# Kernel tuning notes

Measured on AMD Instinct MI355X. Metric: run time of the kernel, lower is better.

Reference implementation:

```python
import math
import jax, jax.numpy as jnp
from jax import lax

D_MODEL = 2048
BATCH = 4
SEQ = 2048
DEPTH = 2

D_FF = 256 * ((8 * D_MODEL // 3 + 255) // 256)
HEAD_DIM = 128
A_HEADS = D_MODEL // (2 * HEAD_DIM)
A_WIDTH = A_HEADS * HEAD_DIM
MOBA_BLOCK = 256
MOBA_TOPK = 3
MOBA_QUERY_BLOCK = 64
ROPE_THETA = 10000.0
G_GROUPS = A_HEADS
G_DIM = HEAD_DIM
G_WIDTH = G_GROUPS * G_DIM
GMLP_CHUNK = 128
AB_IN = 3 * A_WIDTH + 2 * G_WIDTH
AB_MIX = A_WIDTH + G_WIDTH
DN_QK_HEADS = D_MODEL // 128
DN_V_HEADS = 2 * DN_QK_HEADS
DN_HEAD_DIM = 128
DN_QK_WIDTH = DN_QK_HEADS * DN_HEAD_DIM
DN_V_WIDTH = DN_V_HEADS * DN_HEAD_DIM
DN_CONV_DIM = 2 * DN_QK_WIDTH + DN_V_WIDTH
DN_IN = DN_CONV_DIM + DN_V_WIDTH + 2 * DN_V_HEADS
DN_CONV = 4
DN_CHUNK = 64
DEEPNORM_ALPHA = (2 * DEPTH) ** 0.25
DEEPNORM_BETA = (8 * DEPTH) ** -0.25
LN_EPS = 1e-5
RMS_EPS = 1e-6
NEG_INF = -1e30


def layer_norm(x, g, b):
    xf = x.astype(jnp.float32)
    mu = jnp.mean(xf, axis=-1, keepdims=True)
    xc = xf - mu
    var = jnp.mean(xc * xc, axis=-1, keepdims=True)
    y = xc * lax.rsqrt(var + LN_EPS) * g.astype(jnp.float32) + b.astype(jnp.float32)
    return y.astype(x.dtype)


def swiglu(x, w_gate, w_up, w_down):
    return (jax.nn.silu(x @ w_gate) * (x @ w_up)) @ w_down


def rope(x):
    s, d = x.shape[2], x.shape[3]
    half = d // 2
    inv = jnp.exp(-math.log(ROPE_THETA) * jnp.arange(half, dtype=jnp.float32) * (2.0 / d))
    ang = jnp.arange(s, dtype=jnp.float32)[:, None] * inv[None, :]
    cos, sin = jnp.cos(ang), jnp.sin(ang)
    xf = x.astype(jnp.float32)
    x1, x2 = xf[..., :half], xf[..., half:]
    return jnp.concatenate([x1 * cos - x2 * sin, x2 * cos + x1 * sin], axis=-1).astype(x.dtype)


def moba_attention(q, k, v):
    b, h, s, d = q.shape
    nb = -(-s // MOBA_BLOCK)
    pad = nb * MOBA_BLOCK - s
    kp = jnp.pad(k, ((0, 0), (0, 0), (0, pad), (0, 0)))
    vp = jnp.pad(v, ((0, 0), (0, 0), (0, pad), (0, 0)))
    k_blocks = kp.reshape(b, h, nb, MOBA_BLOCK, d)
    v_blocks = vp.reshape(b, h, nb, MOBA_BLOCK, d)
    k_mean = jnp.mean(k_blocks.astype(jnp.float32), axis=3)
    gate = jnp.einsum('bhsd,bhnd->bhsn', q.astype(jnp.float32), k_mean)
    q_blk = jnp.arange(s) // MOBA_BLOCK
    past = jnp.arange(nb)[None, :] < q_blk[:, None]
    gate = jnp.where(past[None, None], gate, NEG_INF)
    n_sel = min(MOBA_TOPK, nb)
    _, sel = lax.top_k(gate, n_sel)
    sel_valid = jnp.arange(n_sel)[None, :] < q_blk[:, None]
    scale = d ** -0.5
    b_idx = jnp.arange(b)[:, None, None, None]
    h_idx = jnp.arange(h)[None, :, None, None]
    qb = MOBA_QUERY_BLOCK

    def attend_block(i):
        start = i * qb
        qi = lax.dynamic_slice_in_dim(q, start, qb, axis=2)
        si = lax.dynamic_slice_in_dim(sel, start, qb, axis=2)
        vi = lax.dynamic_slice_in_dim(sel_valid, start, qb, axis=0)
        qpos = start + jnp.arange(qb)
        kg = k_blocks[b_idx, h_idx, si]
        vg = v_blocks[b_idx, h_idx, si]
        s_sel = jnp.einsum('bhqd,bhqnkd->bhqnk', qi, kg, preferred_element_type=jnp.float32) * scale
        s_sel = jnp.where(vi[None, None, :, :, None], s_sel, NEG_INF).reshape(b, h, qb, n_sel * MOBA_BLOCK)
        own = start // MOBA_BLOCK
        k_own = lax.dynamic_index_in_dim(k_blocks, own, axis=2, keepdims=False)
        v_own = lax.dynamic_index_in_dim(v_blocks, own, axis=2, keepdims=False)
        kpos = own * MOBA_BLOCK + jnp.arange(MOBA_BLOCK)
        s_own = jnp.einsum('bhqd,bhkd->bhqk', qi, k_own, preferred_element_type=jnp.float32) * scale
        s_own = jnp.where((kpos[None, :] <= qpos[:, None])[None, None], s_own, NEG_INF)
        p = jax.nn.softmax(jnp.concatenate([s_sel, s_own], axis=-1), axis=-1).astype(v.dtype)
        p_sel = p[..., :n_sel * MOBA_BLOCK].reshape(b, h, qb, n_sel, MOBA_BLOCK)
        p_own = p[..., n_sel * MOBA_BLOCK:]
        return (jnp.einsum('bhqnk,bhqnkd->bhqd', p_sel, vg)
                + jnp.einsum('bhqk,bhkd->bhqd', p_own, v_own))

    out = lax.map(attend_block, jnp.arange(s // qb))
    return out.transpose(1, 2, 0, 3, 4).reshape(b, h, s, d)


def chunked_spatial_gating(u, v, ln_g, ln_b, w_s, b_s):
    b, s, _ = u.shape
    u = jax.nn.gelu(u).reshape(b, s, G_GROUPS, G_DIM)
    vf = jax.nn.gelu(v).astype(jnp.float32).reshape(b, s, G_GROUPS, G_DIM)
    mu = jnp.mean(vf, axis=-1, keepdims=True)
    vc = vf - mu
    var = jnp.mean(vc * vc, axis=-1, keepdims=True)
    vn = (vc * lax.rsqrt(var + LN_EPS) * ln_g.reshape(G_GROUPS, G_DIM).astype(jnp.float32)
          + ln_b.reshape(G_GROUPS, G_DIM).astype(jnp.float32)).astype(u.dtype)
    vn = vn.reshape(b, s // GMLP_CHUNK, GMLP_CHUNK, G_GROUPS, G_DIM)
    causal = jnp.tril(jnp.ones((GMLP_CHUNK, GMLP_CHUNK), dtype=bool))
    w = jnp.where(causal[None], w_s, jnp.zeros_like(w_s))
    mixed = jnp.einsum('gts,bnsgd->bntgd', w, vn) + b_s.T[None, None, :, :, None]
    return (u * mixed.reshape(b, s, G_GROUPS, G_DIM)).reshape(b, s, G_WIDTH)


def mixer_ab(x, w_in, ln_g, ln_b, w_s, b_s, w_out):
    b, s, _ = x.shape
    hcat = x @ w_in
    q = hcat[..., :A_WIDTH]
    k = hcat[..., A_WIDTH:2 * A_WIDTH]
    v = hcat[..., 2 * A_WIDTH:3 * A_WIDTH]
    gu = hcat[..., 3 * A_WIDTH:3 * A_WIDTH + G_WIDTH]
    gv = hcat[..., 3 * A_WIDTH + G_WIDTH:]
    heads = lambda t: t.reshape(b, s, A_HEADS, HEAD_DIM).transpose(0, 2, 1, 3)
    a_out = moba_attention(rope(heads(q)), rope(heads(k)), heads(v))
    a_out = a_out.transpose(0, 2, 1, 3).reshape(b, s, A_WIDTH)
    g_out = chunked_spatial_gating(gu, gv, ln_g, ln_b, w_s, b_s)
    return jnp.concatenate([a_out, g_out], axis=-1) @ w_out


def causal_conv_silu(x, w):
    kw = w.shape[0]
    s = x.shape[1]
    xp = jnp.pad(x, ((0, 0), (kw - 1, 0), (0, 0)))
    y = xp[:, 0:s] * w[0]
    for j in range(1, kw):
        y = y + xp[:, j:j + s] * w[j]
    return jax.nn.silu(y)


def gated_delta_rule(q, k, v, g, beta):
    b, s, h, dk = q.shape
    dv = v.shape[-1]
    c = DN_CHUNK
    n = s // c

    def to_chunks(t):
        t = t.reshape(b, n, c, h, *t.shape[3:])
        return jnp.swapaxes(jnp.moveaxis(t, 1, 0), 2, 3)

    q, k, v, g, beta = map(to_chunks, (q, k, v, g, beta))
    gc = jnp.cumsum(g, axis=-1)
    incl = jnp.tril(jnp.ones((c, c), dtype=bool))
    strict = jnp.tril(jnp.ones((c, c), dtype=bool), -1)
    decay = jnp.exp(jnp.where(incl, gc[..., :, None] - gc[..., None, :], -jnp.inf))
    kb = k * beta[..., None]
    vb = v * beta[..., None]
    a_low = jnp.where(strict, jnp.einsum('nbhck,nbhek->nbhce', kb, k) * decay, 0.0)
    t_sys = a_low + jnp.eye(c, dtype=a_low.dtype)
    u = lax.linalg.triangular_solve(t_sys, vb, left_side=True, lower=True, unit_diagonal=True)
    w = lax.linalg.triangular_solve(t_sys, kb * jnp.exp(gc)[..., None], left_side=True, lower=True,
                                    unit_diagonal=True)
    attn = jnp.einsum('nbhck,nbhek->nbhce', q, k) * decay
    q_dec = q * jnp.exp(gc)[..., None]
    k_dec = k * jnp.exp(gc[..., -1:] - gc)[..., None]
    g_last = jnp.exp(gc[..., -1])

    def step(state, xs):
        u_c, w_c, qd_c, a_c, kd_c, gl_c = xs
        v_new = u_c - jnp.einsum('bhck,bhkv->bhcv', w_c, state)
        o_c = jnp.einsum('bhck,bhkv->bhcv', qd_c, state) + jnp.einsum('bhce,bhev->bhcv', a_c, v_new)
        state = state * gl_c[..., None, None] + jnp.einsum('bhck,bhcv->bhkv', kd_c, v_new)
        return state, o_c

    state0 = jnp.zeros((b, h, dk, dv), jnp.float32)
    _, o = lax.scan(step, state0, (u, w, q_dec, attn, k_dec, g_last))
    o = jnp.moveaxis(jnp.swapaxes(o, 2, 3), 0, 1)
    return o.reshape(b, s, h, dv)


def mixer_dn(x, w_in, conv_w, a_log, dt_bias, norm_g, w_out):
    b, s, _ = x.shape
    hcat = x @ w_in
    off = DN_CONV_DIM + DN_V_WIDTH
    qkv = causal_conv_silu(hcat[..., :DN_CONV_DIM], conv_w)
    z = hcat[..., DN_CONV_DIM:off]
    bb = hcat[..., off:off + DN_V_HEADS]
    aa = hcat[..., off + DN_V_HEADS:]
    q = qkv[..., :DN_QK_WIDTH].reshape(b, s, DN_QK_HEADS, DN_HEAD_DIM).astype(jnp.float32)
    k = qkv[..., DN_QK_WIDTH:2 * DN_QK_WIDTH].reshape(b, s, DN_QK_HEADS, DN_HEAD_DIM).astype(jnp.float32)
    v = qkv[..., 2 * DN_QK_WIDTH:].reshape(b, s, DN_V_HEADS, DN_HEAD_DIM).astype(jnp.float32)
    q = q * lax.rsqrt(jnp.sum(q * q, axis=-1, keepdims=True) + RMS_EPS) * (DN_HEAD_DIM ** -0.5)
    k = k * lax.rsqrt(jnp.sum(k * k, axis=-1, keepdims=True) + RMS_EPS)
    rep = DN_V_HEADS // DN_QK_HEADS
    q = jnp.repeat(q, rep, axis=2)
    k = jnp.repeat(k, rep, axis=2)
    beta = jax.nn.sigmoid(bb.astype(jnp.float32))
    g = -jnp.exp(a_log.astype(jnp.float32)) * jax.nn.softplus(aa.astype(jnp.float32) + dt_bias.astype(jnp.float32))
    o = gated_delta_rule(q, k, v, g, beta)
    zf = z.reshape(b, s, DN_V_HEADS, DN_HEAD_DIM).astype(jnp.float32)
    o = (o * lax.rsqrt(jnp.mean(o * o, axis=-1, keepdims=True) + RMS_EPS)
         * norm_g.astype(jnp.float32) * jax.nn.silu(zf))
    return o.reshape(b, s, DN_V_WIDTH).astype(x.dtype) @ w_out


def setup_inputs(seed: int = 0) -> dict:
    key = jax.random.key(seed)
    ks = jax.random.split(key, 24)
    f32 = jnp.float32
    ne = (DEPTH + 1) // 2
    no = DEPTH // 2

    def nrm(k, shape, scale):
        return jax.random.normal(k, shape, f32) * scale

    dt = jnp.exp(jax.random.uniform(ks[20], (no, DN_V_HEADS), f32)
                 * (math.log(0.1) - math.log(0.001)) + math.log(0.001))
    dt = jnp.maximum(dt, 1e-4)
    return {
        'x': nrm(ks[0], (BATCH, SEQ, D_MODEL), 1.0),
        'ffn1_w_gate': nrm(ks[1], (DEPTH, D_MODEL, D_FF), D_MODEL ** -0.5),
        'ffn1_w_up': nrm(ks[2], (DEPTH, D_MODEL, D_FF), D_MODEL ** -0.5),
# ... rest of the reference not shown
```

## Files before the change

kernel.hip:

```cpp
#include <hip/hip_runtime.h>
#include <hip/hip_cooperative_groups.h>
#include <cstdio>
#include <cstdint>
namespace cg = cooperative_groups;
namespace pg8 {
#define PG8_LAS __attribute__((address_space(3)))
typedef unsigned short bf16_t;
typedef short bf16x8 __attribute__((ext_vector_type(8)));
typedef float f32x4 __attribute__((ext_vector_type(4)));
typedef unsigned u32x4 __attribute__((ext_vector_type(4)));
constexpr int BM = 256, BK = 64, HALF = 128, HTB = HALF * BK * 2  , STAGE_BYTES = 8 * HTB, NXCD = 8, WGM = 8;

__host__ __device__ __forceinline__ int lds_byte(int r, int c) { const int st = (r >> 4) * 2 + (c >> 5), rr = r & 15, cc = c & 31, ob = rr * 64 + cc * 2; return st * 1024 + (ob ^ (((ob >> 9) & 1) << 5)); }
__host__ __device__ __forceinline__ void stage_rc(int b, int& R, int& C) { const int st = b / 1024, sb = b % 1024, swz = sb ^ (((sb >> 9) & 1) << 5); R = (st >> 1) * 16 + swz / 64; C = (st & 1) * 32 + (swz % 64) / 2; }
__host__ __device__ __forceinline__ int perm32(int rho) { const int n = rho >> 4, i = rho & 15; return 8 * (i >> 2) + 4 * n + (i & 3); }

struct Unit { int pm, pn; };
struct Gemm { const bf16_t* A; const bf16_t* Bt; int M, N, K; };

struct StaticOrder {
    int nM, nN, nwg, G, c;
    __host__ __device__ void init(int M, int N, int G_, int c_) { nM = M / BM; nN = N / BM; nwg = nM * nN; G = G_; c = c_; }
    __host__ __device__ bool next(int i, Unit& u) const {
        const long L = (long)i * G + c; if (L >= nwg) return false;
// ... 484 lines not shown
#pragma unroll
        for (int j = 0; j < 19; ++j) { const int t = t0 - 3 + j; raw[j] = (u32x4){0u, 0u, 0u, 0u}; if (t >= 0) raw[j] = *(const u32x4*)(src + ((size_t)b * SEQ + t) * 4096); }
        float xa[8], xb[8], xc[8], xd[8];
        unpack8(raw[0], xa); unpack8(raw[1], xb); unpack8(raw[2], xc);
#pragma unroll
        for (int tt = 0; tt < 16; ++tt) { const size_t row = (size_t)b * SEQ + t0 + tt;
            unpack8(raw[tt + 3], xd);
            float y[8]; float ss = 0.f;
#pragma unroll
            for (int i = 0; i < 8; ++i) { y[i] = pg8::silu_f(xa[i] * w[0][i] + xb[i] * w[1][i] + xc[i] * w[2][i] + xd[i] * w[3][i]); ss += y[i] * y[i]; xa[i] = xb[i]; xb[i] = xc[i]; xc[i] = xd[i]; }
            float sc = 1.0f;
            if (hs < 32) { sc = rsqrtf(sum16(ss) + RMS_EPS) * (hs < 16 ? 0.08838834764831845f : 1.0f); }
            u32x4 o; o.x = pk2(y[0] * sc, y[1] * sc); o.y = pk2(y[2] * sc, y[3] * sc); o.z = pk2(y[4] * sc, y[5] * sc); o.w = pk2(y[6] * sc, y[7] * sc);
            bf16_t* dst = hs < 16 ? QN + row * 2048 + ch : (hs < 32 ? KN + row * 2048 + (ch - 2048) : V + row * 4096 + (ch - 4096));
            *(u32x4*)dst = o; }
    }
    for (int i = blockIdx.x * NTHREADS + threadIdx.x; i < M * 32; i += gridDim.x * NTHREADS) { const int row = i >> 5, h = i & 31;
        const float bb = BA[(size_t)row * 64 + h], aa = BA[(size_t)row * 64 + 32 + h];
        BETA[i] = 1.0f / (1.0f + expf(-bb));
        const float x = aa + dt_bias[h]; const float sp = x > 20.f ? x : log1pf(expf(x));
        G[i] = -expf(a_log[h]) * sp; }
}

constexpr int DA_KS = 0, DA_QS = 17408, DA_VBT = 34816, DA_KBGT = 53248, DA_KT = 71680, DA_AM = 90112, DA_TB = 107520, DA_GC = 116736, DA_BT = 116992, DA_EG = 117248;
DI void dna_item(const bf16_t* QN, const bf16_t* KN, const bf16_t* V, const float* G, const float* BETA,
                 bf16_t* Wimg, bf16_t* Uimg, bf16_t* Aimg, bf16_t* Qimg, bf16_t* KTimg, float* EGt, float* DKt, int item, LAS unsigned char* lds, int tid) {
    const int hv = item & 31, n = (item >> 5) & 31, b = item >> 10, hk = hv >> 1;
    const int lane = tid & 63, wave = __builtin_amdgcn_readfirstlane(tid >> 6), r32 = lane & 31, hi = lane >> 5;
    const size_t row0 = (size_t)b * SEQ + n * 64;
    const int itemk = (b * 32 + n) * 16 + hk;
    LAS bf16_t* Ks = (LAS bf16_t*)(lds + DA_KS); LAS bf16_t* Qs = (LAS bf16_t*)(lds + DA_QS);
    LAS bf16_t* vbT = (LAS bf16_t*)(lds + DA_VBT); LAS bf16_t* kbgT = (LAS bf16_t*)(lds + DA_KBGT); LAS bf16_t* kT = (LAS bf16_t*)(lds + DA_KT);
    LAS float* Am = (LAS float*)(lds + DA_AM); LAS bf16_t* Tb = (LAS bf16_t*)(lds + DA_TB);
    LAS float* gcs = (LAS float*)(lds + DA_GC); LAS float* bts = (LAS float*)(lds + DA_BT); LAS float* egs = (LAS float*)(lds + DA_EG);
    if (wave == 0) { float x = G[(row0 + lane) * 32 + hv];
#pragma unroll
        for (int o = 1; o < 64; o <<= 1) { const float t = __shfl_up(x, o); if (lane >= o) x += t; }
        gcs[lane] = x; egs[lane] = __expf(x); bts[lane] = BETA[(row0 + lane) * 32 + hv];
        const float gl = __shfl(x, 63); const int c5 = lane & 31, ti = (((lane >> 5) * 2 + ((c5 >> 2) & 1)) * 16) + (c5 & 3) + 4 * (c5 >> 3);
        EGt[(size_t)item * 64 + ti] = __expf(x); DKt[(size_t)item * 64 + ti] = __expf(gl - x); }
    __syncthreads();
#pragma unroll
    for (int i = 0; i < 2; ++i) { const int p = tid + 512 * i, e = p >> 4, c8 = (p & 15) * 8;
        const float be = bts[e], bg = be * egs[e];
        const u32x4 kr = *(const u32x4*)(KN + (row0 + e) * 2048 + hk * 128 + c8);
        *(LAS u32x4*)(Ks + e * 136 + c8) = kr;
        const u32x4 qr = *(const u32x4*)(QN + (row0 + e) * 2048 + hk * 128 + c8);
        *(LAS u32x4*)(Qs + e * 136 + c8) = qr;
        const u32x4 vr = *(const u32x4*)(V + (row0 + e) * 4096 + hv * 128 + c8);
        const unsigned kw[4] = {kr.x, kr.y, kr.z, kr.w}, vw[4] = {vr.x, vr.y, vr.z, vr.w};
#pragma unroll
        for (int j = 0; j < 4; ++j) {
            kT[(c8 + 2 * j) * 72 + e] = (bf16_t)(kw[j] & 0xffffu); kT[(c8 + 2 * j + 1) * 72 + e] = (bf16_t)(kw[j] >> 16);
            kbgT[(c8 + 2 * j) * 72 + e] = f2bf(bflo(kw[j]) * bg); kbgT[(c8 + 2 * j + 1) * 72 + e] = f2bf(bfhi(kw[j]) * bg);
            vbT[(c8 + 2 * j) * 72 + e] = f2bf(bflo(vw[j]) * be); vbT[(c8 + 2 * j + 1) * 72 + e] = f2bf(bfhi(vw[j]) * be); } }
    __syncthreads();
    if (wave < 3) { const int ct = wave == 0 ? 0 : 1, et = wave == 2 ? 1 : 0;
        f32x16 acc;
#pragma unroll
        for (int r = 0; r < 16; ++r) acc[r] = 0.f;
#pragma unroll
        for (int st = 0; st < 8; ++st) acc = MFMA32(*(const LAS bf16x8*)(Ks + (32 * ct + r32) * 136 + 16 * st + 8 * hi), *(const LAS bf16x8*)(Ks + (32 * et + r32) * 136 + 16 * st + 8 * hi), acc);
        const int e = 32 * et + r32; const float ge = gcs[e];
#pragma unroll
        for (int r = 0; r < 16; ++r) { const int c = 32 * ct + crow(r, hi); Am[c * 68 + e] = (e < c) ? bts[c] * acc[r] * __expf(gcs[c] - ge) : 0.f; }
    } else if (wave < 6) { const int w3 = wave - 3, et = w3 == 2 ? 1 : 0, ct = w3 == 0 ? 0 : 1;
        f32x16 acc;
#pragma unroll
        for (int r = 0; r < 16; ++r) acc[r] = 0.f;
#pragma unroll
        for (int st = 0; st < 8; ++st) acc = MFMA32(*(const LAS bf16x8*)(Ks + (32 * et + r32) * 136 + 16 * st + 8 * hi), *(const LAS bf16x8*)(Qs + (32 * ct + r32) * 136 + 16 * st + 8 * hi), acc);
        const int c = 32 * ct + r32; const float gcc = gcs[c];
#pragma unroll
        for (int r = 0; r < 16; ++r) { const int e = 32 * et + crow(r, hi); acc[r] = (e <= c) ? acc[r] * __expf(gcc - gcs[e]) : 0.f; }
#pragma unroll
        for (int s = 0; s < 2; ++s) *(u32x4*)(Aimg + ((((size_t)item * 4 + ct * 2 + et) * 2 + s) * 512 + lane * 8)) =
            __builtin_bit_cast(u32x4, pack8(acc[8 * s], acc[8 * s + 1], acc[8 * s + 2], acc[8 * s + 3], acc[8 * s + 4], acc[8 * s + 5], acc[8 * s + 6], acc[8 * s + 7]));
    } else if ((hv & 1) == 0) { const int t2 = tid - 384;
#pragma unroll
        for (int i = 0; i < 8; ++i) { const int p = t2 + 128 * i, ln = p & 63, s = (p >> 6) & 1, tl = p >> 7, lr = ln & 31, lh = ln >> 5;
            const int ct = tl >> 2, kt = tl & 3;
            const LAS bf16_t* src = Qs + (32 * ct + lr) * 136 + 32 * kt + 16 * s + 4 * lh;
            const u32x2 lo = *(const LAS u32x2*)src, hh = *(const LAS u32x2*)(src + 8);
            *(u32x4*)(Qimg + ((((size_t)itemk * 8 + tl) * 2 + s) * 512 + ln * 8)) = (u32x4){lo.x, lo.y, hh.x, hh.y}; }
#pragma unroll
        for (int i = 0; i < 8; ++i) { const int p = t2 + 128 * i, ln = p & 63, s = (p >> 6) & 1, tl = p >> 7, lr = ln & 31, lh = ln >> 5;
            const int kt = tl >> 1, ct = tl & 1;
            const LAS bf16_t* src = kT + (32 * kt + lr) * 72 + 32 * ct + 16 * s + 4 * lh;
            const u32x2 lo = *(const LAS u32x2*)src, hh = *(const LAS u32x2*)(src + 8);
            *(u32x4*)(KTimg + ((((size_t)itemk * 8 + tl) * 2 + s) * 512 + ln * 8)) = (u32x4){lo.x, lo.y, hh.x, hh.y}; }
    }
    __syncthreads();
    if (wave == 0) {
        float T[64]; int zoff; asm volatile("v_mov_b32 %0, 0" : "=v"(zoff));
        const LAS float* Amz = Am + zoff;
#pragma unroll
        for (int i = 0; i < 64; ++i) { float acc = (i == lane) ? 1.f : 0.f;
#pragma unroll
            for (int q = 0; q < (i + 3) / 4; ++q) { const f32x4 a4 = *(const LAS f32x4*)(Amz + i * 68 + 4 * q);
                if (4 * q + 0 < i) acc -= a4.x * T[4 * q + 0];
                if (4 * q + 1 < i) acc -= a4.y * T[4 * q + 1];
                if (4 * q + 2 < i) acc -= a4.z * T[4 * q + 2];
                if (4 * q + 3 < i) acc -= a4.w * T[4 * q + 3]; }
            T[i] = acc; Tb[i * 72 + lane] = f2bf(acc); }
    }
    __syncthreads();
    { const int ct = wave >> 2, vt = wave & 3;
        f32x16 acc;
#pragma unroll
        for (int r = 0; r < 16; ++r) acc[r] = 0.f;
        for (int es = 0; es < 2 * (ct + 1); ++es) acc = MFMA32(*(const LAS bf16x8*)(Tb + (32 * ct + r32) * 72 + 16 * es + 8 * hi), *(const LAS bf16x8*)(vbT + (32 * vt + r32) * 72 + 16 * es + 8 * hi), acc);
        bf16_t* dst = Uimg + (((size_t)item * 4 + vt) * 2 + ct) * 1024 + lane * 16;
#pragma unroll
        for (int s = 0; s < 2; ++s) *(u32x4*)(dst + 8 * s) = __builtin_bit_cast(u32x4, pack8(acc[8 * s], acc[8 * s + 1], acc[8 * s + 2], acc[8 * s + 3], acc[8 * s + 4], acc[8 * s + 5], acc[8 * s + 6], acc[8 * s + 7])); }
    { const int kt = wave >> 1, ct = wave & 1;
        f32x16 acc;
#pragma unroll
        for (int r = 0; r < 16; ++r) acc[r] = 0.f;
        for (int es = 0; es < 2 * (ct + 1); ++es) acc = MFMA32(*(const LAS bf16x8*)(kbgT + (32 * kt + r32) * 72 + 16 * es + 8 * hi), *(const LAS bf16x8*)(Tb + (32 * ct + r32) * 72 + 16 * es + 8 * hi), acc);
#pragma unroll
        for (int s = 0; s < 2; ++s) *(u32x4*)(Wimg + ((((size_t)item * 8 + ct * 4 + kt) * 2 + s) * 512 + lane * 8)) =
            __builtin_bit_cast(u32x4, pack8(-acc[8 * s], -acc[8 * s + 1], -acc[8 * s + 2], -acc[8 * s + 3], -acc[8 * s + 4], -acc[8 * s + 5], -acc[8 * s + 6], -acc[8 * s + 7])); }
    __syncthreads();
}

DI f32x16 ld_img16(const bf16_t* p) { const u32x4 a = *(const u32x4*)p, b = *(const u32x4*)(p + 8); f32x16 v;
    v[0] = bflo(a.x); v[1] = bfhi(a.x); v[2] = bflo(a.y); v[3] = bfhi(a.y); v[4] = bflo(a.z); v[5] = bfhi(a.z); v[6] = bflo(a.w); v[7] = bfhi(a.w);
    v[8] = bflo(b.x); v[9] = bfhi(b.x); v[10] = bflo(b.y); v[11] = bfhi(b.y); v[12] = bflo(b.z); v[13] = bfhi(b.z); v[14] = bflo(b.w); v[15] = bfhi(b.w); return v; }
#define PACKS(x, s) pack8((x)[8 * (s)], (x)[8 * (s) + 1], (x)[8 * (s) + 2], (x)[8 * (s) + 3], (x)[8 * (s) + 4], (x)[8 * (s) + 5], (x)[8 * (s) + 6], (x)[8 * (s) + 7])
#define LDF(p) (((const bf16x8*)(p))[lane])
#define DNB_FENCE asm volatile("" ::: "memory")
#define LD_WQ(F, kt) do { F[0] = LDF(Wp + ((0 * 4 + (kt)) * 2 + 0) * 512); F[1] = LDF(Wp + ((0 * 4 + (kt)) * 2 + 1) * 512); F[2] = LDF(Wp + ((1 * 4 + (kt)) * 2 + 0) * 512); F[3] = LDF(Wp + ((1 * 4 + (kt)) * 2 + 1) * 512); \
                          F[4] = LDF(Qp + ((0 * 4 + (kt)) * 2 + 0) * 512); F[5] = LDF(Qp + ((0 * 4 + (kt)) * 2 + 1) * 512); F[6] = LDF(Qp + ((1 * 4 + (kt)) * 2 + 0) * 512); F[7] = LDF(Qp + ((1 * 4 + (kt)) * 2 + 1) * 512); } while (0)
#define CMP_WQ(F, kt) do { const bf16x8 sb0 = PACKS(S[kt], 0), sb1 = PACKS(S[kt], 1); \
        vn[0] = MFMA32(F[0], sb0, vn[0]); vn[1] = MFMA32(F[2], sb0, vn[1]); o[0] = MFMA32(F[4], sb0, o[0]); o[1] = MFMA32(F[6], sb0, o[1]); \
        vn[0] = MFMA32(F[1], sb1, vn[0]); vn[1] = MFMA32(F[3], sb1, vn[1]); o[0] = MFMA32(F[5], sb1, o[0]); o[1] = MFMA32(F[7], sb1, o[1]); } while (0)
#define LD_KT(F, kt0) do { _Pragma("unroll") for (int q_ = 0; q_ < 8; ++q_) F[q_] = LDF(Kp + ((kt0) * 4 + q_) * 512); } while (0)
#define CMP_KT(F, kt0) do { _Pragma("unroll") for (int k_ = 0; k_ < 2; ++k_) { _Pragma("unroll") for (int r_ = 0; r_ < 16; ++r_) S[(kt0) + k_][r_] *= egl; \
        S[(kt0) + k_] = MFMA32(F[4 * k_ + 0], d00, S[(kt0) + k_]); S[(kt0) + k_] = MFMA32(F[4 * k_ + 1], d01, S[(kt0) + k_]); \
        S[(kt0) + k_] = MFMA32(F[4 * k_ + 2], d10, S[(kt0) + k_]); S[(kt0) + k_] = MFMA32(F[4 * k_ + 3], d11, S[(kt0) + k_]); } } while (0)
#define DNB_SETPTR(nn) do { const size_t item_ = ((size_t)b * 32 + (nn)) * 32 + hv, itemk_ = ((size_t)b * 32 + (nn)) * 16 + hk; \
        Wp = Wimg + item_ * 8192; Qp = Qimg + itemk_ * 8192; Kp = KTimg + itemk_ * 8192; Ap = Aimg + item_ * 4096; \
        Up = Uimg + (item_ * 4 + vs) * 2048; Ep = EG + item_ * 64; Dp = DK + item_ * 64; row0 = (size_t)b * SEQ + (nn) * 64; } while (0)
#define LD_U() do { u0 = ((const u32x4*)Up)[2 * lane]; u1 = ((const u32x4*)Up)[2 * lane + 1]; u2 = ((const u32x4*)Up)[128 + 2 * lane]; u3 = ((const u32x4*)Up)[128 + 2 * lane + 1]; } while (0)
#define DNB_CHUNK(F, nn) do { \
        { const unsigned uu0[8] = {u0.x, u0.y, u0.z, u0.w, u1.x, u1.y, u1.z, u1.w}, uu1[8] = {u2.x, u2.y, u2.z, u2.w, u3.x, u3.y, u3.z, u3.w}; \
          _Pragma("unroll") for (int q_ = 0; q_ < 8; ++q_) { vn[0][2 * q_] = bflo(uu0[q_]); vn[0][2 * q_ + 1] = bfhi(uu0[q_]); vn[1][2 * q_] = bflo(uu1[q_]); vn[1][2 * q_ + 1] = bfhi(uu1[q_]); } } \
        _Pragma("unroll") for (int ct = 0; ct < 2; ++ct) _Pragma("unroll") for (int r = 0; r < 16; ++r) o[ct][r] = 0.f; \
        CMP_WQ(F, 0); DNB_FENCE; LD_WQ(F, 1); DNB_FENCE; \
        CMP_WQ(F, 1); DNB_FENCE; LD_WQ(F, 2); DNB_FENCE; \
        CMP_WQ(F, 2); DNB_FENCE; LD_WQ(F, 3); DNB_FENCE; \
        CMP_WQ(F, 3); DNB_FENCE; \
// ... 117 lines not shown
            __builtin_amdgcn_fence(__ATOMIC_ACQUIRE, "agent");
            asm volatile("s_waitcnt vmcnt(0)" ::: "memory");
        }
    }
    __syncthreads();
}

constexpr int N_PHASES = 25;
DI void gemm_swiglu(LAS unsigned char* lds, const bf16_t* A, const bf16_t* Wt, bf16_t* H) {
    pg8::Gemm g{A, Wt, M, 2 * DFF, D}; pg8::StaticOrder S; S.init(M, 2 * DFF, (int)gridDim.x, (int)blockIdx.x);
    pg8::EpiSwiGLU E{H, DFF};
    pg8::gemm_phase<pg8::EpiSwiGLU, pg8::StaticOrder, true, true>(lds, g, S, E);
}
DI void gemm_resid(LAS unsigned char* lds, const bf16_t* A, const bf16_t* Wt, int K, const float* resid, float* out, float scale) {
    pg8::Gemm g{A, Wt, M, D, K}; pg8::StaticOrder S; S.init(M, D, (int)gridDim.x, (int)blockIdx.x);
    pg8::EpiResid E{resid, out, D, ALPHA, scale};
    pg8::gemm_phase<pg8::EpiResid, pg8::StaticOrder, true, true>(lds, g, S, E);
}
__global__ void __launch_bounds__(NTHREADS, 2) fwd_kernel(Args args) {
    extern __shared__ __attribute__((aligned(16))) unsigned char lds_raw[];
    LAS unsigned char* lds = (LAS unsigned char*)lds_raw;
    cg::grid_group grid = cg::this_grid();
    const int tid = threadIdx.x, lane = tid & 63, wave = __builtin_amdgcn_readfirstlane(tid >> 6);
    const Args* const ap = &args;
    const int lo = args.ph_lo, hi = args.ph_hi;
    { volatile LAS unsigned* st = (volatile LAS unsigned*)(lds + LDS_BYTES - 64); if (tid < 16) st[tid] = 0u; }
    __syncthreads();
    const XcdBarrier xbar = xcd_barrier_post((unsigned*)(args.ws + WS_BAR), (volatile LAS unsigned*)(lds + LDS_BYTES - 64));
#define PHASE(k) if (lo <= (k) && (k) < hi && ((k) == lo || (((k) == lo + 1) ? (grid.sync(), true) : (xcd_barrier(xbar), true))))
#define ARGS_RELOAD() unsigned char* const ws = ap->ws
#define WSP(T, off) ((T*)(ws + (off)))
    PHASE(0) { ARGS_RELOAD(); p0_prologue(*ap, lds, wave, lane); }
    PHASE(1) { ARGS_RELOAD(); gemm_swiglu(lds, WSP(bf16_t, WS_XB), WSP(bf16_t, WS_WGU1_0), WSP(bf16_t, WS_BIG)); }
    PHASE(2) { ARGS_RELOAD(); gemm_resid(lds, WSP(bf16_t, WS_BIG), WSP(bf16_t, WS_WD1_0), DFF, ap->in[0], ap->out, 0.5f); }
    PHASE(3) { ARGS_RELOAD(); ln_phase(ap->out, WSP(bf16_t, WS_XB), ap->in[7] + 0 * D, ap->in[8] + 0 * D, wave, lane); }
    PHASE(4) { ARGS_RELOAD(); pg8::Gemm g{WSP(bf16_t, WS_XB), WSP(bf16_t, WS_WABIN), M, AB_IN, D}; pg8::StaticOrder S; S.init(M, AB_IN, (int)gridDim.x, (int)blockIdx.x);
        pg8::EpiPlain E{WSP(bf16_t, WS_BIG), AB_IN};
        pg8::gemm_phase<pg8::EpiPlain, pg8::StaticOrder, true, true>(lds, g, S, E); }
    PHASE(5) { ARGS_RELOAD();
        for (int it = blockIdx.x; it < 256; it += gridDim.x)
            rope_item(WSP(bf16_t, WS_BIG), WSP(bf16_t, WS_QR), WSP(bf16_t, WS_KR), WSP(bf16_t, WS_VT), WSP(float, WS_KMEAN), it, (LAS float*)lds, tid);
        for (int it = blockIdx.x; it < 512; it += gridDim.x)
            gmlp_item(WSP(bf16_t, WS_BIG), ap->in[10], ap->in[11], ap->in[12], ap->in[13], WSP(bf16_t, WS_CAT), it, lds, wave, lane);
    }
    PHASE(6) { ARGS_RELOAD();
        for (int wg = blockIdx.x; wg < 256; wg += gridDim.x) { const int bh = wg >> 3, sub = wg & 7;
            moba_wave(WSP(bf16_t, WS_QR), WSP(bf16_t, WS_KR), WSP(bf16_t, WS_VT), WSP(float, WS_KMEAN), WSP(bf16_t, WS_CAT), bh, wave * 8 + sub, lane); }
    }
    PHASE(7) { ARGS_RELOAD(); gemm_resid(lds, WSP(bf16_t, WS_CAT), WSP(bf16_t, WS_WABOUT), D, ap->out, ap->out, 1.0f); }
    PHASE(8) { ARGS_RELOAD(); ln_phase(ap->out, WSP(bf16_t, WS_XB), ap->in[7] + 1 * D, ap->in[8] + 1 * D, wave, lane); }
    PHASE(9) { ARGS_RELOAD(); gemm_swiglu(lds, WSP(bf16_t, WS_XB), WSP(bf16_t, WS_WGU2_0), WSP(bf16_t, WS_BIG)); }
    PHASE(10) { ARGS_RELOAD(); gemm_resid(lds, WSP(bf16_t, WS_BIG), WSP(bf16_t, WS_WD2_0), DFF, ap->out, ap->out, 0.5f); }
    PHASE(11) { ARGS_RELOAD(); ln_phase(ap->out, WSP(bf16_t, WS_XB), ap->in[7] + 2 * D, ap->in[8] + 2 * D, wave, lane); }
    PHASE(12) { ARGS_RELOAD(); gemm_swiglu(lds, WSP(bf16_t, WS_XB), WSP(bf16_t, WS_WGU1_1), WSP(bf16_t, WS_BIG)); }
    PHASE(13) { ARGS_RELOAD(); gemm_resid(lds, WSP(bf16_t, WS_BIG), WSP(bf16_t, WS_WD1_1), DFF, ap->out, ap->out, 0.5f); }
    PHASE(14) { ARGS_RELOAD(); ln_phase(ap->out, WSP(bf16_t, WS_XB), ap->in[7] + 3 * D, ap->in[8] + 3 * D, wave, lane); }
    PHASE(15) { ARGS_RELOAD(); pg8::Gemm g{WSP(bf16_t, WS_XB), WSP(bf16_t, WS_WDNIN), M, DN_IN_PAD, D}; pg8::StaticOrder S; S.init(M, DN_IN_PAD, (int)gridDim.x, (int)blockIdx.x);
        pg8::EpiDnIn E{WSP(bf16_t, WS_BIG), WSP(float, WS_BA)};
        pg8::gemm_phase<pg8::EpiDnIn, pg8::StaticOrder, true, true>(lds, g, S, E); }
    PHASE(16) { ARGS_RELOAD(); dnp_phase(WSP(bf16_t, WS_BIG), WSP(bf16_t, WS_BIG) + (size_t)M * 4096, WSP(float, WS_BA), ap->in[16], ap->in[17], ap->in[18],
                          WSP(bf16_t, WS_QN), WSP(bf16_t, WS_KN), WSP(bf16_t, WS_V), WSP(float, WS_G), WSP(float, WS_BETA), wave, lane); }
    PHASE(17) { ARGS_RELOAD();
        for (int it = blockIdx.x; it < 4096; it += gridDim.x)
            dna_item(WSP(bf16_t, WS_QN), WSP(bf16_t, WS_KN), WSP(bf16_t, WS_V), WSP(float, WS_G), WSP(float, WS_BETA),
                     WSP(bf16_t, WS_WIMG), WSP(bf16_t, WS_UIMG), WSP(bf16_t, WS_AIMG), WSP(bf16_t, WS_QIMG), WSP(bf16_t, WS_KTIMG), WSP(float, WS_GC), WSP(float, WS_GC + MiB), it, lds, tid);
    }
    PHASE(18) { ARGS_RELOAD();
        if (wave < 4) for (int it = blockIdx.x; it < 128; it += gridDim.x)
            dnb_wave(WSP(bf16_t, WS_WIMG), WSP(bf16_t, WS_UIMG), WSP(bf16_t, WS_AIMG), WSP(bf16_t, WS_QIMG), WSP(bf16_t, WS_KTIMG), WSP(float, WS_GC), WSP(float, WS_GC + MiB), WSP(bf16_t, WS_OG), it, wave, lane);
    }
    PHASE(19) { ARGS_RELOAD(); dnc_phase(WSP(bf16_t, WS_OG), WSP(bf16_t, WS_BIG) + (size_t)2 * M * 4096, ap->in[19], wave, lane); }
    PHASE(20) { ARGS_RELOAD(); gemm_resid(lds, WSP(bf16_t, WS_OG), WSP(bf16_t, WS_WDNOUT), 4096, ap->out, ap->out, 1.0f); }
    PHASE(21) { ARGS_RELOAD(); ln_phase(ap->out, WSP(bf16_t, WS_XB), ap->in[7] + 4 * D, ap->in[8] + 4 * D, wave, lane); }
    PHASE(22) { ARGS_RELOAD(); gemm_swiglu(lds, WSP(bf16_t, WS_XB), WSP(bf16_t, WS_WGU2_1), WSP(bf16_t, WS_BIG)); }
    PHASE(23) { ARGS_RELOAD(); gemm_resid(lds, WSP(bf16_t, WS_BIG), WSP(bf16_t, WS_WD2_1), DFF, ap->out, ap->out, 0.5f); }
    PHASE(24) { ARGS_RELOAD(); ln_phase(ap->out, WSP(bf16_t, WS_XB), ap->in[7] + 5 * D, ap->in[8] + 5 * D, wave, lane); }
}

extern "C" void kernel_launch(void* const* d_in, const int* in_sizes, int n_in, void* d_out, int out_size, void* d_ws, size_t ws_size, hipStream_t stream) {
    static int grid = 0;
    if (grid == 0) {
        if (n_in != 21 || out_size != M * D || ws_size < WS_END) { fprintf(stderr, "kernel_launch: unexpected shapes (n_in %d out %d ws %zu)\n", n_in, out_size, ws_size); grid = -1; return; }
        int dev = 0, cus = 0, per_cu = 0;
        (void)hipGetDevice(&dev); (void)hipDeviceGetAttribute(&cus, hipDeviceAttributeMultiprocessorCount, dev);
        (void)hipFuncSetAttribute((const void*)fwd_kernel, hipFuncAttributeMaxDynamicSharedMemorySize, LDS_BYTES);
        (void)hipOccupancyMaxActiveBlocksPerMultiprocessor(&per_cu, (const void*)fwd_kernel, NTHREADS, LDS_BYTES);
        if (per_cu < 1) { fprintf(stderr, "kernel_launch: occupancy query says %d blocks/CU\n", per_cu); per_cu = 1; }
        (void)hipGetLastError();
// ... 12 lines not shown
```

Baseline: 4.029 ms.

## Restructure DeltaNet chunk prep to one item per wave with blocked triangular inverse

The per-chunk DeltaNet preparation used to run one item per 512-thread block, with several block-wide barriers and most waves idle during the 64x64 triangular solve. It now runs one item per wave, each wave using its own LDS slice. The inverse is built from two 32x32 diagonal solves (one per half-wave) plus an MFMA off-diagonal block, and K/Q fragments are loaded straight into registers. This removes the block syncs and the single-wave serial solve, in exchange for higher register and LDS pressure per wave. Kernel arguments are also read through the kernarg segment pointer, and the LDS barrier scratch area is made smaller.

Result: faster. 3.774 ms (-6.3%).

```diff
diff --git a/kernel.hip b/kernel.hip
--- a/kernel.hip
+++ b/kernel.hip
@@ -530,112 +530,158 @@
         G[i] = -expf(a_log[h]) * sp; }
 }
 
-constexpr int DA_KS = 0, DA_QS = 17408, DA_VBT = 34816, DA_KBGT = 53248, DA_KT = 71680, DA_AM = 90112, DA_TB = 107520, DA_GC = 116736, DA_BT = 116992, DA_EG = 117248;
-DI void dna_item(const bf16_t* QN, const bf16_t* KN, const bf16_t* V, const float* G, const float* BETA,
-                 bf16_t* Wimg, bf16_t* Uimg, bf16_t* Aimg, bf16_t* Qimg, bf16_t* KTimg, float* EGt, float* DKt, int item, LAS unsigned char* lds, int tid) {
-    const int hv = item & 31, n = (item >> 5) & 31, b = item >> 10, hk = hv >> 1;
-    const int lane = tid & 63, wave = __builtin_amdgcn_readfirstlane(tid >> 6), r32 = lane & 31, hi = lane >> 5;
-    const size_t row0 = (size_t)b * SEQ + n * 64;
-    const int itemk = (b * 32 + n) * 16 + hk;
-    LAS bf16_t* Ks = (LAS bf16_t*)(lds + DA_KS); LAS bf16_t* Qs = (LAS bf16_t*)(lds + DA_QS);
-    LAS bf16_t* vbT = (LAS bf16_t*)(lds + DA_VBT); LAS bf16_t* kbgT = (LAS bf16_t*)(lds + DA_KBGT); LAS bf16_t* kT = (LAS bf16_t*)(lds + DA_KT);
-    LAS float* Am = (LAS float*)(lds + DA_AM); LAS bf16_t* Tb = (LAS bf16_t*)(lds + DA_TB);
-    LAS float* gcs = (LAS float*)(lds + DA_GC); LAS float* bts = (LAS float*)(lds + DA_BT); LAS float* egs = (LAS float*)(lds + DA_EG);
-    if (wave == 0) { float x = G[(row0 + lane) * 32 + hv];
-#pragma unroll
-        for (int o = 1; o < 64; o <<= 1) { const float t = __shfl_up(x, o); if (lane >= o) x += t; }
-        gcs[lane] = x; egs[lane] = __expf(x); bts[lane] = BETA[(row0 + lane) * 32 + hv];
-        const float gl = __shfl(x, 63); const int c5 = lane & 31, ti = (((lane >> 5) * 2 + ((c5 >> 2) & 1)) * 16) + (c5 & 3) + 4 * (c5 >> 3);
-        EGt[(size_t)item * 64 + ti] = __expf(x); DKt[(size_t)item * 64 + ti] = __expf(gl - x); }
-    __syncthreads();
-#pragma unroll
-    for (int i = 0; i < 2; ++i) { const int p = tid + 512 * i, e = p >> 4, c8 = (p & 15) * 8;
-        const float be = bts[e], bg = be * egs[e];
-        const u32x4 kr = *(const u32x4*)(KN + (row0 + e) * 2048 + hk * 128 + c8);
-        *(LAS u32x4*)(Ks + e * 136 + c8) = kr;
-        const u32x4 qr = *(const u32x4*)(QN + (row0 + e) * 2048 + hk * 128 + c8);
-        *(LAS u32x4*)(Qs + e * 136 + c8) = qr;
-        const u32x4 vr = *(const u32x4*)(V + (row0 + e) * 4096 + hv * 128 + c8);
-        const unsigned kw[4] = {kr.x, kr.y, kr.z, kr.w}, vw[4] = {vr.x, vr.y, vr.z, vr.w};
-#pragma unroll
-        for (int j = 0; j < 4; ++j) {
-            kT[(c8 + 2 * j) * 72 + e] = (bf16_t)(kw[j] & 0xffffu); kT[(c8 + 2 * j + 1) * 72 + e] = (bf16_t)(kw[j] >> 16);
-            kbgT[(c8 + 2 * j) * 72 + e] = f2bf(bflo(kw[j]) * bg); kbgT[(c8 + 2 * j + 1) * 72 + e] = f2bf(bfhi(kw[j]) * bg);
-            vbT[(c8 + 2 * j) * 72 + e] = f2bf(bflo(vw[j]) * be); vbT[(c8 + 2 * j + 1) * 72 + e] = f2bf(bfhi(vw[j]) * be); } }
-    __syncthreads();
-    if (wave < 3) { const int ct = wave == 0 ? 0 : 1, et = wave == 2 ? 1 : 0;
+#define PACKS(x, s) pack8((x)[8 * (s)], (x)[8 * (s) + 1], (x)[8 * (s) + 2], (x)[8 * (s) + 3], (x)[8 * (s) + 4], (x)[8 * (s) + 5], (x)[8 * (s) + 6], (x)[8 * (s) + 7])
+constexpr int DW_STRIDE = 18432;
+constexpr int DW_A00 = 0, DW_A11 = 4608, DW_A10 = 9216, DW_TT0 = 11776, DW_T11 = 14336, DW_GC = 16896, DW_BT = 17152;
+constexpr int DW_TB = 0, DW_X = 9216, DW_X2 = 13824;
+#define LDSW() asm volatile("s_waitcnt lgkmcnt(0)" ::: "memory")
+DI void dna_wave(const bf16_t* QN, const bf16_t* KN, const bf16_t* V, const float* G, const float* BETA,
+                 bf16_t* Wimg, bf16_t* Uimg, bf16_t* Aimg, bf16_t* Qimg, bf16_t* KTimg, float* EGt, float* DKt, int item, LAS unsigned char* wl, int lane) {
+    asm volatile("" : "+v"(lane));
+    const int hv = item & 31, n = (item >> 5) & 31, b = item >> 10, hk = hv >> 1, r32 = lane & 31, hi = lane >> 5;
+    int itemv = item; asm volatile("" : "+v"(itemv));
+    const size_t row0 = (size_t)(itemv >> 10) * SEQ + ((itemv >> 5) & 31) * 64;
+    const int itemk = ((itemv >> 10) * 32 + ((itemv >> 5) & 31)) * 16 + ((itemv & 31) >> 1);
+    LAS float* A00 = (LAS float*)(wl + DW_A00); LAS float* A11 = (LAS float*)(wl + DW_A11);
+    LAS bf16_t* A10b = (LAS bf16_t*)(wl + DW_A10); LAS bf16_t* TT0 = (LAS bf16_t*)(wl + DW_TT0); LAS bf16_t* T11 = (LAS bf16_t*)(wl + DW_T11);
+    LAS float* gcs = (LAS float*)(wl + DW_GC); LAS float* bts = (LAS float*)(wl + DW_BT);
+    float gx = G[(row0 + lane) * 32 + hv];
+#pragma unroll
+    for (int o = 1; o < 64; o <<= 1) { const float t = __shfl_up(gx, o); if (lane >= o) gx += t; }
+    const float mybeta = BETA[(row0 + lane) * 32 + hv], myeg = __expf(gx);
+    gcs[lane] = gx; bts[lane] = mybeta;
+    { const float gl = __shfl(gx, 63); const int c5 = lane & 31, ti = (((lane >> 5) * 2 + ((c5 >> 2) & 1)) * 16) + (c5 & 3) + 4 * (c5 >> 3);
+      EGt[(size_t)itemv * 64 + ti] = myeg; DKt[(size_t)itemv * 64 + ti] = __expf(gl - gx); }
+    bf16x8 kf[2][8], qf[2][8];
+    { const bf16_t* kp = KN + (row0 + r32) * 2048 + hk * 128 + 8 * hi; const bf16_t* qp = QN + (row0 + r32) * 2048 + hk * 128 + 8 * hi;
+#pragma unroll
+      for (int t2 = 0; t2 < 2; ++t2)
+#pragma unroll
+          for (int st = 0; st < 8; ++st) { kf[t2][st] = *(const bf16x8*)(kp + (size_t)t2 * 32 * 2048 + 16 * st); qf[t2][st] = *(const bf16x8*)(qp + (size_t)t2 * 32 * 2048 + 16 * st); } }
+    LDSW();
+#pragma unroll
+    for (int tl = 0; tl < 3; ++tl) { const int ct = tl == 0 ? 0 : 1, et = tl == 1 ? 1 : 0;
         f32x16 acc;
 #pragma unroll
         for (int r = 0; r < 16; ++r) acc[r] = 0.f;
 #pragma unroll
-        for (int st = 0; st < 8; ++st) acc = MFMA32(*(const LAS bf16x8*)(Ks + (32 * ct + r32) * 136 + 16 * st + 8 * hi), *(const LAS bf16x8*)(Ks + (32 * et + r32) * 136 + 16 * st + 8 * hi), acc);
+        for (int st = 0; st < 8; ++st) acc = MFMA32(kf[ct][st], kf[et][st], acc);
         const int e = 32 * et + r32; const float ge = gcs[e];
 #pragma unroll
-        for (int r = 0; r < 16; ++r) { const int c = 32 * ct + crow(r, hi); Am[c * 68 + e] = (e < c) ? bts[c] * acc[r] * __expf(gcs[c] - ge) : 0.f; }
-    } else if (wave < 6) { const int w3 = wave - 3, et = w3 == 2 ? 1 : 0, ct = w3 == 0 ? 0 : 1;
+        for (int r = 0; r < 16; ++r) { const int cl = crow(r, hi), c = 32 * ct + cl; const float val = (e < c) ? bts[c] * acc[r] * __expf(gcs[c] - ge) : 0.f;
+            if (tl == 0) A00[cl * 36 + r32] = val; else if (tl == 1) A11[cl * 36 + r32] = val; else A10b[cl * 40 + r32] = f2bf(val); } }
+#pragma unroll
+    for (int tl = 0; tl < 3; ++tl) { const int et = tl == 2 ? 1 : 0, ct = tl == 0 ? 0 : 1;
         f32x16 acc;
 #pragma unroll
         for (int r = 0; r < 16; ++r) acc[r] = 0.f;
 #pragma unroll
-        for (int st = 0; st < 8; ++st) acc = MFMA32(*(const LAS bf16x8*)(Ks + (32 * et + r32) * 136 + 16 * st + 8 * hi), *(const LAS bf16x8*)(Qs + (32 * ct + r32) * 136 + 16 * st + 8 * hi), acc);
+        for (int st = 0; st < 8; ++st) acc = MFMA32(kf[et][st], qf[ct][st], acc);
         const int c = 32 * ct + r32; const float gcc = gcs[c];
 #pragma unroll
         for (int r = 0; r < 16; ++r) { const int e = 32 * et + crow(r, hi); acc[r] = (e <= c) ? acc[r] * __expf(gcc - gcs[e]) : 0.f; }
 #pragma unroll
-        for (int s = 0; s < 2; ++s) *(u32x4*)(Aimg + ((((size_t)item * 4 + ct * 2 + et) * 2 + s) * 512 + lane * 8)) =
-            __builtin_bit_cast(u32x4, pack8(acc[8 * s], acc[8 * s + 1], acc[8 * s + 2], acc[8 * s + 3], acc[8 * s + 4], acc[8 * s + 5], acc[8 * s + 6], acc[8 * s + 7]));
-    } else if ((hv & 1) == 0) { const int t2 = tid - 384;
-#pragma unroll
-        for (int i = 0; i < 8; ++i) { const int p = t2 + 128 * i, ln = p & 63, s = (p >> 6) & 1, tl = p >> 7, lr = ln & 31, lh = ln >> 5;
-            const int ct = tl >> 2, kt = tl & 3;
-            const LAS bf16_t* src = Qs + (32 * ct + lr) * 136 + 32 * kt + 16 * s + 4 * lh;
-            const u32x2 lo = *(const LAS u32x2*)src, hh = *(const LAS u32x2*)(src + 8);
-            *(u32x4*)(Qimg + ((((size_t)itemk * 8 + tl) * 2 + s) * 512 + ln * 8)) = (u32x4){lo.x, lo.y, hh.x, hh.y}; }
-#pragma unroll
-        for (int i = 0; i < 8; ++i) { const int p = t2 + 128 * i, ln = p & 63, s = (p >> 6) & 1, tl = p >> 7, lr = ln & 31, lh = ln >> 5;
-            const int kt = tl >> 1, ct = tl & 1;
-            const LAS bf16_t* src = kT + (32 * kt + lr) * 72 + 32 * ct + 16 * s + 4 * lh;
-            const u32x2 lo = *(const LAS u32x2*)src, hh = *(const LAS u32x2*)(src + 8);
-            *(u32x4*)(KTimg + ((((size_t)itemk * 8 + tl) * 2 + s) * 512 + ln * 8)) = (u32x4){lo.x, lo.y, hh.x, hh.y}; }
-    }
-    __syncthreads();
-    if (wave == 0) {
-        float T[64]; int zoff; asm volatile("v_mov_b32 %0, 0" : "=v"(zoff));
-        const LAS float* Amz = Am + zoff;
-#pragma unroll
-        for (int i = 0; i < 64; ++i) { float acc = (i == lane) ? 1.f : 0.f;
-#pragma unroll
-            for (int q = 0; q < (i + 3) / 4; ++q) { const f32x4 a4 = *(const LAS f32x4*)(Amz + i * 68 + 4 * q);
-                if (4 * q + 0 < i) acc -= a4.x * T[4 * q + 0];
-                if (4 * q + 1 < i) acc -= a4.y * T[4 * q + 1];
-                if (4 * q + 2 < i) acc -= a4.z * T[4 * q + 2];
-                if (4 * q + 3 < i) acc -= a4.w * T[4 * q + 3]; }
-            T[i] = acc; Tb[i * 72 + lane] = f2bf(acc); }
-    }
-    __syncthreads();
-    { const int ct = wave >> 2, vt = wave & 3;
-        f32x16 acc;
-#pragma unroll
-        for (int r = 0; r < 16; ++r) acc[r] = 0.f;
-        for (int es = 0; es < 2 * (ct + 1); ++es) acc = MFMA32(*(const LAS bf16x8*)(Tb + (32 * ct + r32) * 72 + 16 * es + 8 * hi), *(const LAS bf16x8*)(vbT + (32 * vt + r32) * 72 + 16 * es + 8 * hi), acc);
-        bf16_t* dst = Uimg + (((size_t)item * 4 + vt) * 2 + ct) * 1024 + lane * 16;
-#pragma unroll
-        for (int s = 0; s < 2; ++s) *(u32x4*)(dst + 8 * s) = __builtin_bit_cast(u32x4, pack8(acc[8 * s], acc[8 * s + 1], acc[8 * s + 2], acc[8 * s + 3], acc[8 * s + 4], acc[8 * s + 5], acc[8 * s + 6], acc[8 * s + 7])); }
-    { const int kt = wave >> 1, ct = wave & 1;
-        f32x16 acc;
-#pragma unroll
-        for (int r = 0; r < 16; ++r) acc[r] = 0.f;
-        for (int es = 0; es < 2 * (ct + 1); ++es) acc = MFMA32(*(const LAS bf16x8*)(kbgT + (32 * kt + r32) * 72 + 16 * es + 8 * hi), *(const LAS bf16x8*)(Tb + (32 * ct + r32) * 72 + 16 * es + 8 * hi), acc);
-#pragma unroll
-        for (int s = 0; s < 2; ++s) *(u32x4*)(Wimg + ((((size_t)item * 8 + ct * 4 + kt) * 2 + s) * 512 + lane * 8)) =
-            __builtin_bit_cast(u32x4, pack8(-acc[8 * s], -acc[8 * s + 1], -acc[8 * s + 2], -acc[8 * s + 3], -acc[8 * s + 4], -acc[8 * s + 5], -acc[8 * s + 6], -acc[8 * s + 7])); }
-    __syncthreads();
+        for (int s = 0; s < 2; ++s) *(u32x4*)(Aimg + ((((size_t)itemv * 4 + ct * 2 + et) * 2 + s) * 512 + lane * 8)) = __builtin_bit_cast(u32x4, PACKS(acc, s)); }
+    if ((hv & 1) == 0) {
+#pragma unroll 1
+        for (int ct = 0; ct < 2; ++ct)
+#pragma unroll
+            for (int kt = 0; kt < 4; ++kt)
+#pragma unroll
+                for (int s = 0; s < 2; ++s) { const bf16_t* sp = QN + (row0 + 32 * ct + r32) * 2048 + hk * 128 + 32 * kt + 16 * s + 4 * hi;
+                    const u32x2 lo = *(const u32x2*)sp, hh = *(const u32x2*)(sp + 8);
+                    *(u32x4*)(Qimg + ((((size_t)itemk * 8 + ct * 4 + kt) * 2 + s) * 512 + lane * 8)) = (u32x4){lo.x, lo.y, hh.x, hh.y}; } }
+    LDSW();
+    float T[32];
+    { const LAS float* Ab = hi ? A11 : A00;
+#pragma unroll
+      for (int i = 0; i < 32; ++i) { float acc = (i == r32) ? 1.f : 0.f;
+#pragma unroll
+          for (int q = 0; q < (i + 3) / 4; ++q) { const f32x4 a4 = *(const LAS f32x4*)(Ab + i * 36 + 4 * q);
+              if (4 * q + 0 < i) acc -= a4.x * T[4 * q + 0];
+              if (4 * q + 1 < i) acc -= a4.y * T[4 * q + 1];
+              if (4 * q + 2 < i) acc -= a4.z * T[4 * q + 2];
+              if (4 * q + 3 < i) acc -= a4.w * T[4 * q + 3]; }
+          T[i] = acc; } }
+    if (hi) {
+#pragma unroll
+        for (int i = 0; i < 32; ++i) T11[i * 40 + r32] = f2bf(T[i]);
+    } else {
+#pragma unroll
+        for (int q = 0; q < 4; ++q) *(LAS u32x4*)(TT0 + r32 * 40 + 8 * q) = __builtin_bit_cast(u32x4, pack8(T[8 * q], T[8 * q + 1], T[8 * q + 2], T[8 * q + 3], T[8 * q + 4], T[8 * q + 5], T[8 * q + 6], T[8 * q + 7]));
+    }
+    LDSW();
+    f32x16 Xa, Ya;
+#pragma unroll
+    for (int r = 0; r < 16; ++r) { Xa[r] = 0.f; Ya[r] = 0.f; }
+#pragma unroll
+    for (int s = 0; s < 2; ++s) Xa = MFMA32(*(const LAS bf16x8*)(A10b + r32 * 40 + 16 * s + 8 * hi), *(const LAS bf16x8*)(TT0 + r32 * 40 + 16 * s + 8 * hi), Xa);
+#pragma unroll
+    for (int s = 0; s < 2; ++s) { const LAS bf16_t* tp = T11 + r32 * 40 + 16 * s + 4 * hi; const u32x2 lo = *(const LAS u32x2*)tp, hh = *(const LAS u32x2*)(tp + 8);
+        Ya = MFMA32(__builtin_bit_cast(bf16x8, (u32x4){lo.x, lo.y, hh.x, hh.y}), PACKS(Xa, s), Ya); }
+    LDSW();
+    LAS bf16_t* Tb = (LAS bf16_t*)(wl + DW_TB); LAS bf16_t* X = (LAS bf16_t*)(wl + DW_X); LAS bf16_t* X2 = (LAS bf16_t*)(wl + DW_X2);
+    if (hi) {
+#pragma unroll
+        for (int i = 0; i < 32; ++i) Tb[(32 + i) * 72 + 32 + r32] = f2bf(T[i]);
+    } else {
+#pragma unroll
+        for (int i = 0; i < 32; ++i) Tb[i * 72 + r32] = f2bf(T[i]);
+    }
+#pragma unroll
+    for (int r = 0; r < 16; ++r) Tb[(32 + crow(r, hi)) * 72 + r32] = f2bf(-Ya[r]);
+    LDSW();
+    const float be = mybeta, bg = mybeta * myeg;
+#pragma unroll 1
+    for (int vt = 0; vt < 4; ++vt) {
+        { const bf16_t* vp = V + (row0 + lane) * 4096 + hv * 128 + 32 * vt;
+#pragma unroll
+          for (int q = 0; q < 4; ++q) { const u32x4 rv = *(const u32x4*)(vp + 8 * q); float x[8]; unpack8(rv, x);
+#pragma unroll
+              for (int i = 0; i < 8; ++i) X[(8 * q + i) * 72 + lane] = f2bf(x[i] * be); } }
+        LDSW();
+#pragma unroll
+        for (int ct = 0; ct < 2; ++ct) { f32x16 acc;
+#pragma unroll
+            for (int r = 0; r < 16; ++r) acc[r] = 0.f;
+#pragma unroll
+            for (int es = 0; es < 4; ++es) if (es < 2 * (ct + 1)) acc = MFMA32(*(const LAS bf16x8*)(Tb + (32 * ct + r32) * 72 + 16 * es + 8 * hi), *(const LAS bf16x8*)(X + r32 * 72 + 16 * es + 8 * hi), acc);
+            bf16_t* dst = Uimg + (((size_t)itemv * 4 + vt) * 2 + ct) * 1024 + lane * 16;
+#pragma unroll
+            for (int s = 0; s < 2; ++s) *(u32x4*)(dst + 8 * s) = __builtin_bit_cast(u32x4, PACKS(acc, s)); }
+        LDSW();
+    }
+#pragma unroll 1
+    for (int kt = 0; kt < 4; ++kt) {
+        { const bf16_t* kp = KN + (row0 + lane) * 2048 + hk * 128 + 32 * kt;
+#pragma unroll
+          for (int q = 0; q < 4; ++q) { const u32x4 rv = *(const u32x4*)(kp + 8 * q); float x[8]; unpack8(rv, x); const unsigned rw[4] = {rv.x, rv.y, rv.z, rv.w};
+#pragma unroll
+              for (int i = 0; i < 8; ++i) { X[(8 * q + i) * 72 + lane] = f2bf(x[i] * bg); X2[(8 * q + i) * 72 + lane] = (bf16_t)((i & 1) ? (rw[i >> 1] >> 16) : (rw[i >> 1] & 0xffffu)); } } }
+        LDSW();
+#pragma unroll
+        for (int ct = 0; ct < 2; ++ct) { f32x16 acc;
+#pragma unroll
+            for (int r = 0; r < 16; ++r) acc[r] = 0.f;
+#pragma unroll
+            for (int es = 0; es < 4; ++es) if (es < 2 * (ct + 1)) acc = MFMA32(*(const LAS bf16x8*)(X + r32 * 72 + 16 * es + 8 * hi), *(const LAS bf16x8*)(Tb + (32 * ct + r32) * 72 + 16 * es + 8 * hi), acc);
+#pragma unroll
+            for (int r = 0; r < 16; ++r) acc[r] = -acc[r];
+#pragma unroll
+            for (int s = 0; s < 2; ++s) *(u32x4*)(Wimg + ((((size_t)itemv * 8 + ct * 4 + kt) * 2 + s) * 512 + lane * 8)) = __builtin_bit_cast(u32x4, PACKS(acc, s)); }
+        if ((hv & 1) == 0) {
+#pragma unroll
+            for (int ct = 0; ct < 2; ++ct)
+#pragma unroll
+                for (int s = 0; s < 2; ++s) { const LAS bf16_t* sp = X2 + r32 * 72 + 32 * ct + 16 * s + 4 * hi; const u32x2 lo = *(const LAS u32x2*)sp, hh = *(const LAS u32x2*)(sp + 8);
+                    *(u32x4*)(KTimg + ((((size_t)itemk * 8 + kt * 2 + ct) * 2 + s) * 512 + lane * 8)) = (u32x4){lo.x, lo.y, hh.x, hh.y}; } }
+        LDSW();
+    }
 }
 
 DI f32x16 ld_img16(const bf16_t* p) { const u32x4 a = *(const u32x4*)p, b = *(const u32x4*)(p + 8); f32x16 v;
     v[0] = bflo(a.x); v[1] = bfhi(a.x); v[2] = bflo(a.y); v[3] = bfhi(a.y); v[4] = bflo(a.z); v[5] = bfhi(a.z); v[6] = bflo(a.w); v[7] = bfhi(a.w);
     v[8] = bflo(b.x); v[9] = bfhi(b.x); v[10] = bflo(b.y); v[11] = bfhi(b.y); v[12] = bflo(b.z); v[13] = bfhi(b.z); v[14] = bflo(b.w); v[15] = bfhi(b.w); return v; }
-#define PACKS(x, s) pack8((x)[8 * (s)], (x)[8 * (s) + 1], (x)[8 * (s) + 2], (x)[8 * (s) + 3], (x)[8 * (s) + 4], (x)[8 * (s) + 5], (x)[8 * (s) + 6], (x)[8 * (s) + 7])
 #define LDF(p) (((const bf16x8*)(p))[lane])
 #define DNB_FENCE asm volatile("" ::: "memory")
 #define LD_WQ(F, kt) do { F[0] = LDF(Wp + ((0 * 4 + (kt)) * 2 + 0) * 512); F[1] = LDF(Wp + ((0 * 4 + (kt)) * 2 + 1) * 512); F[2] = LDF(Wp + ((1 * 4 + (kt)) * 2 + 0) * 512); F[3] = LDF(Wp + ((1 * 4 + (kt)) * 2 + 1) * 512); \
@@ -799,15 +845,16 @@
     LAS unsigned char* lds = (LAS unsigned char*)lds_raw;
     cg::grid_group grid = cg::this_grid();
     const int tid = threadIdx.x, lane = tid & 63, wave = __builtin_amdgcn_readfirstlane(tid >> 6);
-    const Args* const ap = &args;
+    typedef const Args __attribute__((address_space(4)))* KArgP;
+    KArgP ap = (KArgP)__builtin_amdgcn_kernarg_segment_ptr();
     const int lo = args.ph_lo, hi = args.ph_hi;
-    { volatile LAS unsigned* st = (volatile LAS unsigned*)(lds + LDS_BYTES - 64); if (tid < 16) st[tid] = 0u; }
+    { volatile LAS unsigned* st = (volatile LAS unsigned*)(lds + LDS_BYTES - 16); if (tid < 2) st[tid] = 0u; }
     __syncthreads();
-    const XcdBarrier xbar = xcd_barrier_post((unsigned*)(args.ws + WS_BAR), (volatile LAS unsigned*)(lds + LDS_BYTES - 64));
+    const XcdBarrier xbar = xcd_barrier_post((unsigned*)(args.ws + WS_BAR), (volatile LAS unsigned*)(lds + LDS_BYTES - 16));
 #define PHASE(k) if (lo <= (k) && (k) < hi && ((k) == lo || (((k) == lo + 1) ? (grid.sync(), true) : (xcd_barrier(xbar), true))))
-#define ARGS_RELOAD() unsigned char* const ws = ap->ws
+#define ARGS_RELOAD() asm volatile("" : "+s"(ap)); unsigned char* const ws = ap->ws
 #define WSP(T, off) ((T*)(ws + (off)))
-    PHASE(0) { ARGS_RELOAD(); p0_prologue(*ap, lds, wave, lane); }
+    PHASE(0) { ARGS_RELOAD(); p0_prologue(args, lds, wave, lane); }
     PHASE(1) { ARGS_RELOAD(); gemm_swiglu(lds, WSP(bf16_t, WS_XB), WSP(bf16_t, WS_WGU1_0), WSP(bf16_t, WS_BIG)); }
     PHASE(2) { ARGS_RELOAD(); gemm_resid(lds, WSP(bf16_t, WS_BIG), WSP(bf16_t, WS_WD1_0), DFF, ap->in[0], ap->out, 0.5f); }
     PHASE(3) { ARGS_RELOAD(); ln_phase(ap->out, WSP(bf16_t, WS_XB), ap->in[7] + 0 * D, ap->in[8] + 0 * D, wave, lane); }
@@ -838,9 +885,9 @@
     PHASE(16) { ARGS_RELOAD(); dnp_phase(WSP(bf16_t, WS_BIG), WSP(bf16_t, WS_BIG) + (size_t)M * 4096, WSP(float, WS_BA), ap->in[16], ap->in[17], ap->in[18],
                           WSP(bf16_t, WS_QN), WSP(bf16_t, WS_KN), WSP(bf16_t, WS_V), WSP(float, WS_G), WSP(float, WS_BETA), wave, lane); }
     PHASE(17) { ARGS_RELOAD();
-        for (int it = blockIdx.x; it < 4096; it += gridDim.x)
-            dna_item(WSP(bf16_t, WS_QN), WSP(bf16_t, WS_KN), WSP(bf16_t, WS_V), WSP(float, WS_G), WSP(float, WS_BETA),
-                     WSP(bf16_t, WS_WIMG), WSP(bf16_t, WS_UIMG), WSP(bf16_t, WS_AIMG), WSP(bf16_t, WS_QIMG), WSP(bf16_t, WS_KTIMG), WSP(float, WS_GC), WSP(float, WS_GC + MiB), it, lds, tid);
+        for (int it = blockIdx.x * NWAVES + wave; it < 4096; it += gridDim.x * NWAVES)
+            dna_wave(WSP(bf16_t, WS_QN), WSP(bf16_t, WS_KN), WSP(bf16_t, WS_V), WSP(float, WS_G), WSP(float, WS_BETA),
+                     WSP(bf16_t, WS_WIMG), WSP(bf16_t, WS_UIMG), WSP(bf16_t, WS_AIMG), WSP(bf16_t, WS_QIMG), WSP(bf16_t, WS_KTIMG), WSP(float, WS_GC), WSP(float, WS_GC + MiB), it, lds + wave * DW_STRIDE, lane);
     }
     PHASE(18) { ARGS_RELOAD();
         if (wave < 4) for (int it = blockIdx.x; it < 128; it += gridDim.x)
```
